# Performance work log

Hardware: AMD Instinct MI355X
Metric: run time of the kernel (lower is better)

Reference implementation:

```python
"""Hybrid decoder trunk: 4 layers, each with parallel head groups (Hymba-style).

Per layer (pre-RMSNorm everywhere, plain residual adds):
  x = x + 1/2 * SwiGLU_1(RMSNorm(x))                          (macaron half-step FFN)
  h = RMSNorm(x)
  [zA | q k v] = h @ W_in                                      (single combined projection)
  yA = causal chunked spatial gating unit (gMLP) on zA       (8 channel groups)
  yB = causal differential attention with ALiBi               (4 heads)
  x = x + concat(yA, yB) @ W_out                              (single output projection)
  x = x + 1/2 * SwiGLU_2(RMSNorm(x))                          (macaron half-step FFN)
Final RMSNorm.

Input  x: (BATCH, SEQ, D_MODEL) float32; per-layer weights stacked on a leading DEPTH axis.
Output  : (BATCH, SEQ, D_MODEL).
"""
import math
import jax, jax.numpy as jnp
from jax import lax

D_MODEL = 1024
BATCH = 8
SEQ = 2048
DEPTH = 4

D_FF = ((8 * D_MODEL // 3 + 255) // 256) * 256
MIX_WIDTH = D_MODEL
SGU_WIDTH = MIX_WIDTH // 2
SGU_GROUP_DIM = 64
SGU_GROUPS = SGU_WIDTH // SGU_GROUP_DIM
CHUNK = 128
DIFF_WIDTH = MIX_WIDTH - SGU_WIDTH
DIFF_V_DIM = 128
DIFF_QK_DIM = DIFF_V_DIM // 2
DIFF_HEADS = DIFF_WIDTH // DIFF_V_DIM
IN_COLS = 2 * SGU_WIDTH + 3 * DIFF_WIDTH
Q_BLOCK = 128
EPS = 1e-6
NEG_INF = -1e30


def rmsnorm(x, gain):
    x32 = x.astype(jnp.float32)
    y = x32 * lax.rsqrt(jnp.mean(x32 * x32, axis=-1, keepdims=True) + EPS)
    return (y * gain.astype(jnp.float32)).astype(x.dtype)


def swiglu(h, w_gate, w_up, w_down):
    return (jax.nn.silu(h @ w_gate) * (h @ w_up)) @ w_down


def alibi_slopes(n_heads):
    i = jnp.arange(1, n_heads + 1, dtype=jnp.float32)
    return jnp.exp2(-8.0 * i / n_heads)


def spatial_gating(z, norm_gain, w_s, b_s):
    """Causal chunked gMLP spatial gating unit.
    z: (B, S, 2*SGU_WIDTH) after GELU; norm_gain: (G, dg); w_s: (G, CHUNK, CHUNK); b_s: (G, CHUNK).
    returns (B, S, SGU_WIDTH) = u * (W_s norm(v) + b) within each 128-position chunk."""
    b, s, _ = z.shape
    nc = s // CHUNK
    u = z[..., :SGU_WIDTH].reshape(b, nc, CHUNK, SGU_GROUPS, SGU_GROUP_DIM)
    v = z[..., SGU_WIDTH:].reshape(b, s, SGU_GROUPS, SGU_GROUP_DIM)
    v = rmsnorm(v, norm_gain).reshape(b, nc, CHUNK, SGU_GROUPS, SGU_GROUP_DIM)
    causal = jnp.tril(jnp.ones((CHUNK, CHUNK), dtype=bool))
    w = jnp.where(causal[None], w_s, jnp.zeros_like(w_s))
    gate = jnp.einsum('gts,bcsgd->bctgd', w, v) + jnp.transpose(b_s)[None, None, :, :, None]
    return (u * gate).reshape(b, s, SGU_WIDTH)


def diff_attention(q, k, v, lam, slopes):
    """Causal differential attention with ALiBi on both maps.
    q, k: (B, S, H, 2d); v: (B, S, H, 2d); lam: scalar; slopes: (H,).
    returns (B, S, H, 2d)."""
    b, s, h, _ = q.shape
    nb = s // Q_BLOCK
    scale = DIFF_QK_DIM ** -0.5
    qh = jnp.transpose(q, (0, 2, 1, 3)) * scale
    kh = jnp.transpose(k, (0, 2, 1, 3))
    vh = jnp.transpose(v, (0, 2, 1, 3))
    k1, k2 = kh[..., :DIFF_QK_DIM], kh[..., DIFF_QK_DIM:]
    qb = qh.reshape(b, h, nb, Q_BLOCK, 2 * DIFF_QK_DIM).transpose(2, 0, 1, 3, 4)
    kpos = jnp.arange(s)

    def block(args):
        qblk, i = args
        qpos = i * Q_BLOCK + jnp.arange(Q_BLOCK)
        dist = qpos[:, None] - kpos[None, :]
        bias = -slopes[:, None, None] * dist.astype(jnp.float32)[None]
        causal = dist >= 0

        def probs(qq, kk):
            sc = jnp.einsum('bhqd,bhkd->bhqk', qq, kk).astype(jnp.float32) + bias
            sc = jnp.where(causal, sc, NEG_INF)
            return jax.nn.softmax(sc, axis=-1)

        p = probs(qblk[..., :DIFF_QK_DIM], k1) - lam * probs(qblk[..., DIFF_QK_DIM:], k2)
        return jnp.einsum('bhqk,bhkd->bhqd', p.astype(vh.dtype), vh)

    o = lax.map(block, (qb, jnp.arange(nb)))
    return o.transpose(1, 0, 3, 2, 4).reshape(b, s, h, DIFF_V_DIM)


def setup_inputs(seed: int = 0) -> dict:
    key = jax.random.key(seed)
    ks = jax.random.split(key, 24)
    f32 = jnp.float32

    def nrm(k, shape, scale):
        return jax.random.normal(k, shape, f32) * scale

    def gain(k, shape):
        return 1.0 + 0.02 * jax.random.normal(k, shape, f32)

    return {
        "x": jax.random.normal(ks[0], (BATCH, SEQ, D_MODEL), f32),
        "ffn1_norm": gain(ks[1], (DEPTH, D_MODEL)),
        "ffn1_w_gate": nrm(ks[2], (DEPTH, D_MODEL, D_FF), D_MODEL ** -0.5),
        "ffn1_w_up": nrm(ks[3], (DEPTH, D_MODEL, D_FF), D_MODEL ** -0.5),
        "ffn1_w_down": nrm(ks[4], (DEPTH, D_FF, D_MODEL), D_FF ** -0.5),
        "mix_norm": gain(ks[5], (DEPTH, D_MODEL)),
        "w_in": nrm(ks[6], (DEPTH, D_MODEL, IN_COLS), D_MODEL ** -0.5),
        "sgu_norm": gain(ks[7], (DEPTH, SGU_GROUPS, SGU_GROUP_DIM)),
        "sgu_w": nrm(ks[8], (DEPTH, SGU_GROUPS, CHUNK, CHUNK), 0.5 * CHUNK ** -0.5),
        "sgu_b": 1.0 + 0.01 * jax.random.normal(ks[9], (DEPTH, SGU_GROUPS, CHUNK), f32),
        "lambda_q1": nrm(ks[10], (DEPTH, DIFF_QK_DIM), 0.1),
        "lambda_k1": nrm(ks[11], (DEPTH, DIFF_QK_DIM), 0.1),
        "lambda_q2": nrm(ks[12], (DEPTH, DIFF_QK_DIM), 0.1),
        "lambda_k2": nrm(ks[13], (DEPTH, DIFF_QK_DIM), 0.1),
        "diff_subln": gain(ks[14], (DEPTH, DIFF_V_DIM)),
        "w_out": nrm(ks[15], (DEPTH, MIX_WIDTH, D_MODEL), MIX_WIDTH ** -0.5),
        "ffn2_norm": gain(ks[16], (DEPTH, D_MODEL)),
        "ffn2_w_gate": nrm(ks[17], (DEPTH, D_MODEL, D_FF), D_MODEL ** -0.5),
        "ffn2_w_up": nrm(ks[18], (DEPTH, D_MODEL, D_FF), D_MODEL ** -0.5),
        "ffn2_w_down": nrm(ks[19], (DEPTH, D_FF, D_MODEL), D_FF ** -0.5),
        "final_norm": gain(ks[20], (D_MODEL,)),
    }


def reference(x, ffn1_norm, ffn1_w_gate, ffn1_w_up, ffn1_w_down, mix_norm, w_in,
              sgu_norm, sgu_w, sgu_b, lambda_q1, lambda_k1, lambda_q2, lambda_k2,
              diff_subln, w_out, ffn2_norm, ffn2_w_gate, ffn2_w_up, ffn2_w_down,
              final_norm):
    b, s, _ = x.shape
    slopes = alibi_slopes(DIFF_HEADS)
    for l in range(DEPTH):
        x = x + 0.5 * swiglu(rmsnorm(x, ffn1_norm[l]), ffn1_w_gate[l], ffn1_w_up[l], ffn1_w_down[l])

        h = rmsnorm(x, mix_norm[l])
        proj = h @ w_in[l]
        z_a = jax.nn.gelu(proj[..., :2 * SGU_WIDTH], approximate=False)
        y_a = spatial_gating(z_a, sgu_norm[l], sgu_w[l], sgu_b[l])

        off = 2 * SGU_WIDTH
        q = proj[..., off:off + DIFF_WIDTH].reshape(b, s, DIFF_HEADS, DIFF_V_DIM)
        k = proj[..., off + DIFF_WIDTH:off + 2 * DIFF_WIDTH].reshape(b, s, DIFF_HEADS, DIFF_V_DIM)
        v = proj[..., off + 2 * DIFF_WIDTH:off + 3 * DIFF_WIDTH].reshape(b, s, DIFF_HEADS, DIFF_V_DIM)
        lam_init = 0.8 - 0.6 * math.exp(-0.3 * l)
        lam = (jnp.exp(jnp.sum(lambda_q1[l].astype(jnp.float32) * lambda_k1[l].astype(jnp.float32)))
               - jnp.exp(jnp.sum(lambda_q2[l].astype(jnp.float32) * lambda_k2[l].astype(jnp.float32)))
               + lam_init)
        o = diff_attention(q, k, v, lam, slopes)
        o = rmsnorm(o, diff_subln[l]) * (1.0 - lam_init)
        y_b = o.reshape(b, s, DIFF_WIDTH)

        x = x + jnp.concatenate([y_a, y_b], axis=-1) @ w_out[l]

        x = x + 0.5 * swiglu(rmsnorm(x, ffn2_norm[l]), ffn2_w_gate[l], ffn2_w_up[l], ffn2_w_down[l])
    return rmsnorm(x, final_norm)
```

## Files before the change

### kernel.hip

```cpp
#include <hip/hip_runtime.h>
#include <hip/hip_cooperative_groups.h>
#include <cstdio>
#include <cstdint>
namespace cg = cooperative_groups;
namespace pg8 {
#define PG8_LAS __attribute__((address_space(3)))
typedef unsigned short bf16_t;
typedef short bf16x8 __attribute__((ext_vector_type(8)));
typedef float f32x4 __attribute__((ext_vector_type(4)));
typedef unsigned u32x4 __attribute__((ext_vector_type(4)));
constexpr int BM = 256, BK = 64, HALF = 128, HTB = HALF * BK * 2  , STAGE_BYTES = 8 * HTB, NXCD = 8, WGM = 8;

__host__ __device__ __forceinline__ int lds_byte(int r, int c) { const int st = (r >> 4) * 2 + (c >> 5), rr = r & 15, cc = c & 31, ob = rr * 64 + cc * 2; return st * 1024 + (ob ^ (((ob >> 9) & 1) << 5)); }
__host__ __device__ __forceinline__ void stage_rc(int b, int& R, int& C) { const int st = b / 1024, sb = b % 1024, swz = sb ^ (((sb >> 9) & 1) << 5); R = (st >> 1) * 16 + swz / 64; C = (st & 1) * 32 + (swz % 64) / 2; }
__host__ __device__ __forceinline__ int perm32(int rho) { const int n = rho >> 4, i = rho & 15; return 8 * (i >> 2) + 4 * n + (i & 3); }

struct Unit { int pm, pn; };
struct Gemm { const bf16_t* A; const bf16_t* Bt; int M, N, K; };

struct StaticOrder {
    int nM, nN, nwg, G, c;
    __host__ __device__ void init(int M, int N, int G_, int c_) { nM = M / BM; nN = N / BM; nwg = nM * nN; G = G_; c = c_; }
    __host__ __device__ bool next(int i, Unit& u) const {
        const long L = (long)i * G + c; if (L >= nwg) return false;
// ... 5 lines not shown
    __device__ __forceinline__ void done(const Unit&) const {}
};

typedef float f32x2c_t __attribute__((ext_vector_type(2))); typedef __bf16 bf16x2c_t __attribute__((ext_vector_type(2)));
__device__ __forceinline__ unsigned cvt_pk_bf16(float lo, float hi) { f32x2c_t v = {lo, hi}; bf16x2c_t b = __builtin_convertvector(v, bf16x2c_t); return __builtin_bit_cast(unsigned, b); }
typedef float f32x2 __attribute__((ext_vector_type(2)));
__device__ __forceinline__ f32x2 gelu_pk(f32x2 v) {
    const f32x2 av = __builtin_elementwise_abs(v), d = av * 0.2316418882f + 1.0f;
    f32x2 t; t.x = __builtin_amdgcn_rcpf(d.x); t.y = __builtin_amdgcn_rcpf(d.y);
    f32x2 q = t * 0.5307027145f + (-0.7265760135f); q = q * t + 0.7107068705f; q = q * t + (-0.142248368f); q = q * t + 0.127414796f; q = q * t;
    const f32x2 s = (v * v) * (-0.72134752044f);
    f32x2 e; e.x = __builtin_amdgcn_exp2f(s.x); e.y = __builtin_amdgcn_exp2f(s.y);
    const f32x2 m = v * (q * e), r = v - m;
    f32x2 o; o.x = v.x < 0.f ? m.x : r.x; o.y = v.y < 0.f ? m.y : r.y; return o;
}

__device__ __forceinline__ unsigned short f2bf1(float f) { unsigned u = __builtin_bit_cast(unsigned, f); return (unsigned short)((u + 0x7fffu + ((u >> 16) & 1u)) >> 16); }
constexpr float RMS_EPS = 1e-6f;
__device__ __forceinline__ float xsum16(float v) { const auto r = __builtin_amdgcn_permlane16_swap(__builtin_bit_cast(unsigned, v), __builtin_bit_cast(unsigned, v), false, false); return __builtin_bit_cast(float, (unsigned)r[0]) + __builtin_bit_cast(float, (unsigned)r[1]); }
__device__ __forceinline__ float xsum32(float v) { const auto r = __builtin_amdgcn_permlane32_swap(__builtin_bit_cast(unsigned, v), __builtin_bit_cast(unsigned, v), false, false); return __builtin_bit_cast(float, (unsigned)r[0]) + __builtin_bit_cast(float, (unsigned)r[1]); }
__device__ __forceinline__ void row_rstd8(const float* rowss, int row0, int fq, float (&rsv)[2][4]) {
    f32x4 pv[2][4];
#pragma unroll
    for (int ai = 0; ai < 2; ++ai)
#pragma unroll
        for (int m = 0; m < 4; ++m) pv[ai][m] = *(const f32x4*)(rowss + (size_t)(row0 + ai * HALF + m * 16) * 16 + 4 * fq);
#pragma unroll
    for (int ai = 0; ai < 2; ++ai)
#pragma unroll
        for (int m = 0; m < 4; ++m) rsv[ai][m] = (pv[ai][m][0] + pv[ai][m][1]) + (pv[ai][m][2] + pv[ai][m][3]);
#pragma unroll
    for (int ai = 0; ai < 2; ++ai)
#pragma unroll
        for (int m = 0; m < 4; ++m) rsv[ai][m] = xsum16(rsv[ai][m]);
#pragma unroll
    for (int ai = 0; ai < 2; ++ai)
#pragma unroll
        for (int m = 0; m < 4; ++m) rsv[ai][m] = xsum32(rsv[ai][m]);
#pragma unroll
    for (int ai = 0; ai < 2; ++ai)
#pragma unroll
        for (int m = 0; m < 4; ++m) rsv[ai][m] = __builtin_amdgcn_rsqf(rsv[ai][m] * (1.0f / 1024.0f) + RMS_EPS);
}
__device__ __forceinline__ float row_rstd(const float* rowss, int row, int fq) {
    const f32x4 pv = *(const f32x4*)(rowss + (size_t)row * 16 + 4 * fq);
    float s = (pv[0] + pv[1]) + (pv[2] + pv[3]);
    s += __shfl_xor(s, 16); s += __shfl_xor(s, 32);
    return __builtin_amdgcn_rsqf(s * (1.0f / 1024.0f) + RMS_EPS);
}
struct EpiSwiglu {
    static constexpr bool PERM = true, AFTER_DRAIN = false;
    bf16_t* O; int ldo; const float* rowss;
    __device__ __forceinline__ void operator()(const f32x4 (&acc)[2][2][4][2], const Unit& u, int wr, int wc, int fr, int fq) const {
        const int row0 = u.pm * BM + wr * 64 + fr, col0 = u.pn * HALF + wc * 32 + 8 * fq;
        float rsv[2][4]; row_rstd8(rowss, row0, fq, rsv);
#pragma unroll
        for (int ai = 0; ai < 2; ++ai)
#pragma unroll
            for (int m = 0; m < 4; ++m) {
                const int row = row0 + ai * HALF + m * 16;
                const float rs = rsv[ai][m];
                float o[8]; const float rs2 = rs * rs, nrs = rs * -1.4426950408889634f;
#pragma unroll
                for (int n = 0; n < 2; ++n) {
                    const f32x4 t = (acc[ai][0][m][n] * acc[ai][1][m][n]) * rs2, ea = acc[ai][0][m][n] * nrs;
#pragma unroll
                    for (int e = 0; e < 4; ++e) o[n * 4 + e] = t[e] * __builtin_amdgcn_rcpf(1.0f + __builtin_amdgcn_exp2f(ea[e]));
                }
                u32x4 w; w.x = cvt_pk_bf16(o[0], o[1]); w.y = cvt_pk_bf16(o[2], o[3]); w.z = cvt_pk_bf16(o[4], o[5]); w.w = cvt_pk_bf16(o[6], o[7]);
                *(u32x4*)(O + (size_t)row * ldo + col0) = w;
            }
    }
};
struct EpiResid {
    static constexpr bool PERM = true, AFTER_DRAIN = false;
    const float* Xin; float* X; bf16_t* XB; float* rowss_next; float scale;
    __device__ __forceinline__ void operator()(const f32x4 (&acc)[2][2][4][2], const Unit& u, int wr, int wc, int fr, int fq) const {
        const int row0 = u.pm * BM + wr * 64 + fr, col0 = u.pn * BM + wc * 32 + 8 * fq;
#pragma unroll
        for (int ai = 0; ai < 2; ++ai)
#pragma unroll
          for (int mh = 0; mh < 2; ++mh) {
            f32x4 xv[2][2][2];
#pragma unroll
            for (int mm = 0; mm < 2; ++mm)
#pragma unroll
                for (int bj = 0; bj < 2; ++bj) {
                    const float* xi = Xin + (size_t)(row0 + ai * HALF + (2 * mh + mm) * 16) * 1024 + col0 + bj * HALF;
                    xv[mm][bj][0] = *(const f32x4*)xi; xv[mm][bj][1] = *(const f32x4*)(xi + 4);
                }
#pragma unroll
            for (int mm = 0; mm < 2; ++mm) {
                const int m = 2 * mh + mm;
                const int row = row0 + ai * HALF + m * 16;
                float ss = 0.f;
#pragma unroll
                for (int bj = 0; bj < 2; ++bj) {
                    float* xp = X + (size_t)row * 1024 + col0 + bj * HALF;
                    const f32x4 x0 = xv[mm][bj][0] + acc[ai][bj][m][0] * scale, x1 = xv[mm][bj][1] + acc[ai][bj][m][1] * scale;
                    *(f32x4*)xp = x0; *(f32x4*)(xp + 4) = x1;
                    ss += (x0[0] * x0[0] + x0[1] * x0[1]) + (x0[2] * x0[2] + x0[3] * x0[3]) + (x1[0] * x1[0] + x1[1] * x1[1]) + (x1[2] * x1[2] + x1[3] * x1[3]);
                    u32x4 w; w.x = cvt_pk_bf16(x0[0], x0[1]); w.y = cvt_pk_bf16(x0[2], x0[3]); w.z = cvt_pk_bf16(x1[0], x1[1]); w.w = cvt_pk_bf16(x1[2], x1[3]);
                    *(u32x4*)(XB + (size_t)row * 1024 + col0 + bj * HALF) = w;
                }
                ss = xsum32(xsum16(ss));
                if (fq == 0) rowss_next[(size_t)row * 16 + u.pn * 4 + wc] = ss;
            }
          }
    }
};
struct EpiWin {
    static constexpr bool PERM = true, AFTER_DRAIN = false;
    bf16_t *Z, *Q, *Kb, *Vt; const float* rowss; float qscale;
    __device__ __forceinline__ void operator()(const f32x4 (&acc)[2][2][4][2], const Unit& u, int wr, int wc, int fr, int fq) const {
        const int row0 = u.pm * BM + wr * 64 + fr, cw = wc * 32 + 8 * fq;
        float rsv[2][4]; row_rstd8(rowss, row0, fq, rsv);
#pragma unroll
        for (int ai = 0; ai < 2; ++ai)
#pragma unroll
            for (int m = 0; m < 4; ++m) {
                const int row = row0 + ai * HALF + m * 16;
                const float rs = rsv[ai][m];
                if (u.pn < 4) {
#pragma unroll
                    for (int bj = 0; bj < 2; ++bj) {
                        const f32x4 v0 = acc[ai][bj][m][0] * rs, v1 = acc[ai][bj][m][1] * rs;
                        const f32x2 a = gelu_pk((f32x2){v0[0], v0[1]}), b = gelu_pk((f32x2){v0[2], v0[3]}), c = gelu_pk((f32x2){v1[0], v1[1]}), d = gelu_pk((f32x2){v1[2], v1[3]});
                        u32x4 w; w.x = cvt_pk_bf16(a.x, a.y); w.y = cvt_pk_bf16(b.x, b.y); w.z = cvt_pk_bf16(c.x, c.y); w.w = cvt_pk_bf16(d.x, d.y);
                        *(u32x4*)(Z + (size_t)row * 1024 + u.pn * BM + bj * HALF + cw) = w;
                    }
                } else if (u.pn < 8) {
                    bf16_t* base = (u.pn < 6) ? Q : Kb; const float sc = (u.pn < 6) ? rs * qscale : rs; const int ct = (u.pn & 1) * BM;
#pragma unroll
                    for (int bj = 0; bj < 2; ++bj) {
                        const f32x4 v0 = acc[ai][bj][m][0] * sc, v1 = acc[ai][bj][m][1] * sc;
                        u32x4 w; w.x = cvt_pk_bf16(v0[0], v0[1]); w.y = cvt_pk_bf16(v0[2], v0[3]); w.z = cvt_pk_bf16(v1[0], v1[1]); w.w = cvt_pk_bf16(v1[2], v1[3]);
                        *(u32x4*)(base + (size_t)row * 512 + ct + bj * HALF + cw) = w;
                    }
                } else {
                    const int b = row >> 11, s = row & 2047;
#pragma unroll
                    for (int bj = 0; bj < 2; ++bj) {
                        const int h = 2 * (u.pn - 8) + bj;
                        bf16_t* vp = Vt + ((size_t)(b * 4 + h) * 128 + cw) * 2048 + s;
#pragma unroll
                        for (int n = 0; n < 2; ++n)
#pragma unroll
                            for (int e = 0; e < 4; ++e) vp[(size_t)(n * 4 + e) * 2048] = f2bf1(acc[ai][bj][m][n][e] * rs);
                    }
                }
            }
    }
};
template <class Epi, class Sched, bool ALIGN_EPI = false, bool SP2 = false>
__device__ __forceinline__ void gemm_phase(PG8_LAS unsigned char* lds, const Gemm g, const Sched& S, const Epi& E) {
    int tid_ = threadIdx.x; asm volatile("" : "+v"(tid_));
    const int tid = tid_, wid = __builtin_amdgcn_readfirstlane(tid >> 6), lane = tid & 63, wr = wid >> 2, wc = wid & 3, fr = lane & 15, fq = lane >> 4;
    const int K = g.K, nt = K / BK;
    unsigned voffA[2], voffB[2];
#pragma unroll
    for (int i = 0; i < 2; ++i) { int R, C; stage_rc(tid * 16 + i * 8192, R, C); const int Rb = Epi::PERM ? ((R & ~31) + perm32(R & 31)) : R;
        voffA[i] = (unsigned)(R * K + C) * 2u; voffB[i] = (unsigned)(Rb * K + C) * 2u; }
    const size_t kstep = (size_t)(BK * 2);
    const size_t hstep = (size_t)HALF * K * 2;
    const size_t tstep = 2 * hstep;
    const unsigned ldsw = (unsigned)wid * 1024u;
    const int aoff = lds_byte(wr * 64 + fr, fq * 8), boff = lds_byte(wc * 32 + fr, fq * 8);
#define PG8_SA(b, h) (((b) * 2 + (h)) * HTB)
#define PG8_SB(b, h) ((4 + (b) * 2 + (h)) * HTB)
#define PG8_STAGE(bufoff, gbase, voff) do { _Pragma("unroll") for (int _i = 0; _i < 2; ++_i) \
        __builtin_amdgcn_global_load_lds((const unsigned*)((const char*)(gbase) + (voff)[_i]), (PG8_LAS unsigned*)(lds + (bufoff) + ldsw + _i * 8192), 16, 0, 0); } while (0)
#define PG8_LDA(dst, b, h) do { _Pragma("unroll") for (int m = 0; m < 4; ++m) _Pragma("unroll") for (int k = 0; k < 2; ++k) dst[m][k] = *(const PG8_LAS bf16x8*)(lds + PG8_SA(b, h) + aoff + m * 2048 + k * 1024); } while (0)
#define PG8_LDB(dst, b, h) do { _Pragma("unroll") for (int n = 0; n < 2; ++n) _Pragma("unroll") for (int k = 0; k < 2; ++k) dst[n][k] = *(const PG8_LAS bf16x8*)(lds + PG8_SB(b, h) + boff + n * 2048 + k * 1024); } while (0)
#define PG8_MMA(ai, bj, At, Bt) do { __builtin_amdgcn_s_setprio(1); _Pragma("unroll") for (int m = 0; m < 4; ++m) _Pragma("unroll") for (int n = 0; n < 2; ++n) _Pragma("unroll") for (int k = 0; k < 2; ++k) \
        acc[ai][bj][m][n] = __builtin_amdgcn_mfma_f32_16x16x32_bf16(Bt[n][k], At[m][k], acc[ai][bj][m][n], 0, 0, 0); __builtin_amdgcn_s_setprio(0); } while (0)
#define PG8_WAIT_V(n) asm volatile("s_waitcnt vmcnt(" #n ")" ::: "memory")
#define PG8_WAIT_L(n) asm volatile("s_waitcnt lgkmcnt(" #n ")" ::: "memory")
#define PG8_BAR __builtin_amdgcn_s_barrier()
#define PG8_SCHED __builtin_amdgcn_sched_barrier(0)
    Unit cur, nxt; int ui = 0;
    if (!S.next(0, cur)) return;
    f32x4 acc[2][2][4][2];
#pragma unroll
    for (int a = 0; a < 2; ++a)
#pragma unroll
        for (int b = 0; b < 2; ++b)
#pragma unroll
            for (int m = 0; m < 4; ++m)
#pragma unroll
                for (int n = 0; n < 2; ++n) acc[a][b][m][n] = (f32x4){0.f, 0.f, 0.f, 0.f};
    bf16x8 At[4][2], B0[2][2], B1[2][2];
    const char* cA = (const char*)g.A + (size_t)cur.pm * tstep; const char* cB = (const char*)g.Bt + (size_t)cur.pn * tstep;
    S.a_ready(cur);
    if constexpr (SP2) {
        PG8_STAGE(PG8_SB(0, 0), cB, voffB); PG8_STAGE(PG8_SB(0, 1), cB + hstep, voffB); PG8_STAGE(PG8_SA(0, 0), cA, voffA); PG8_STAGE(PG8_SA(0, 1), cA + hstep, voffA);
        if (wr == 1) PG8_BAR;
        PG8_WAIT_V(2); PG8_BAR;
        PG8_STAGE(PG8_SB(1, 0), cB + kstep, voffB); PG8_STAGE(PG8_SA(1, 0), cA + kstep, voffA); PG8_STAGE(PG8_SB(1, 1), cB + hstep + kstep, voffB);
        PG8_WAIT_V(6); PG8_BAR;
    } else {
        PG8_STAGE(PG8_SB(0, 0), cB, voffB); PG8_STAGE(PG8_SA(0, 0), cA, voffA); PG8_STAGE(PG8_SB(0, 1), cB + hstep, voffB); PG8_STAGE(PG8_SA(0, 1), cA + hstep, voffA);
        if (wr == 1) PG8_BAR;
        PG8_WAIT_V(4); PG8_BAR;
        PG8_STAGE(PG8_SB(1, 0), cB + kstep, voffB); PG8_STAGE(PG8_SA(1, 0), cA + kstep, voffA); PG8_STAGE(PG8_SB(1, 1), cB + hstep + kstep, voffB);
        PG8_WAIT_V(6); PG8_BAR;
    }
    for (;;) {
        const bool has_next = S.next(ui + 1, nxt);
        const char* nA = has_next ? (const char*)g.A + (size_t)nxt.pm * tstep : cA; const char* nB = has_next ? (const char*)g.Bt + (size_t)nxt.pn * tstep : cB;
        for (int t = 0; t < nt; t += 2) {
            const bool last = (t == nt - 2);
            const char* a1 = cA + (size_t)(t + 1) * kstep;
            const char* a2 = last ? nA : cA + (size_t)(t + 2) * kstep; const char* b2 = last ? nB : cB + (size_t)(t + 2) * kstep;
            const char* a3 = a2 + kstep; const char* b3 = b2 + kstep;
            if (last && has_next) S.a_ready(nxt);
            if constexpr (SP2) {
            PG8_LDB(B0, 0, 0); PG8_LDB(B1, 0, 1); PG8_SCHED; PG8_LDA(At, 0, 0); PG8_STAGE(PG8_SA(1, 1), a1 + hstep, voffA);
            PG8_WAIT_V(8); PG8_WAIT_L(0); PG8_BAR; PG8_MMA(0, 0, At, B0); PG8_MMA(0, 1, At, B1); PG8_BAR; PG8_SCHED;
            PG8_LDA(At, 0, 1); PG8_STAGE(PG8_SB(0, 0), b2, voffB); PG8_STAGE(PG8_SB(0, 1), b2 + hstep, voffB); PG8_STAGE(PG8_SA(0, 0), a2, voffA);
            PG8_WAIT_V(8); PG8_WAIT_L(0); PG8_BAR; PG8_MMA(1, 0, At, B0); PG8_MMA(1, 1, At, B1); PG8_BAR; PG8_SCHED;
            PG8_LDB(B0, 1, 0); PG8_LDB(B1, 1, 1); PG8_SCHED; PG8_LDA(At, 1, 0); PG8_STAGE(PG8_SA(0, 1), a2 + hstep, voffA);
            PG8_WAIT_V(8); PG8_WAIT_L(0); PG8_BAR; PG8_MMA(0, 0, At, B0); PG8_MMA(0, 1, At, B1); PG8_BAR; PG8_SCHED;
            PG8_LDA(At, 1, 1); PG8_STAGE(PG8_SB(1, 0), b3, voffB); PG8_STAGE(PG8_SB(1, 1), b3 + hstep, voffB); PG8_STAGE(PG8_SA(1, 0), a3, voffA);
            PG8_WAIT_V(8); PG8_WAIT_L(0); PG8_BAR; PG8_MMA(1, 0, At, B0); PG8_MMA(1, 1, At, B1); PG8_BAR; PG8_SCHED;
            } else {
            PG8_LDB(B0, 0, 0); PG8_SCHED; PG8_LDA(At, 0, 0); PG8_STAGE(PG8_SA(1, 1), a1 + hstep, voffA);
            PG8_WAIT_L(8); PG8_BAR; PG8_WAIT_L(0); PG8_MMA(0, 0, At, B0); PG8_BAR; PG8_SCHED;
            PG8_LDB(B1, 0, 1); PG8_STAGE(PG8_SB(0, 0), b2, voffB);
            PG8_BAR; PG8_WAIT_L(0); PG8_MMA(0, 1, At, B1); PG8_BAR;
            PG8_LDA(At, 0, 1); PG8_STAGE(PG8_SA(0, 0), a2, voffA);
            PG8_BAR; PG8_WAIT_L(0); PG8_MMA(1, 0, At, B0); PG8_BAR; PG8_SCHED;
            PG8_STAGE(PG8_SB(0, 1), b2 + hstep, voffB);
            PG8_WAIT_V(6); PG8_BAR; PG8_MMA(1, 1, At, B1); PG8_BAR;
            PG8_LDB(B0, 1, 0); PG8_SCHED; PG8_LDA(At, 1, 0); PG8_STAGE(PG8_SA(0, 1), a2 + hstep, voffA);
            PG8_WAIT_L(8); PG8_BAR; PG8_WAIT_L(0); PG8_MMA(0, 0, At, B0); PG8_BAR; PG8_SCHED;
            PG8_LDB(B1, 1, 1); PG8_STAGE(PG8_SB(1, 0), b3, voffB);
            PG8_BAR; PG8_WAIT_L(0); PG8_MMA(0, 1, At, B1); PG8_BAR;
            PG8_LDA(At, 1, 1); PG8_STAGE(PG8_SA(1, 0), a3, voffA);
            PG8_BAR; PG8_WAIT_L(0); PG8_MMA(1, 0, At, B0); PG8_BAR; PG8_SCHED;
            PG8_STAGE(PG8_SB(1, 1), b3 + hstep, voffB);
            PG8_WAIT_V(6); PG8_BAR; PG8_MMA(1, 1, At, B1); PG8_BAR;
            }
        }
        if constexpr (ALIGN_EPI) { if (wr == 0) PG8_BAR; }
        if constexpr (!Epi::AFTER_DRAIN) { E(acc, cur, wr, wc, fr, fq); S.done(cur); }
        if (!has_next) break;
#pragma unroll
        for (int a = 0; a < 2; ++a)
#pragma unroll
            for (int b = 0; b < 2; ++b)
#pragma unroll
                for (int m = 0; m < 4; ++m)
#pragma unroll
                    for (int n = 0; n < 2; ++n) acc[a][b][m][n] = (f32x4){0.f, 0.f, 0.f, 0.f};
        cur = nxt; cA = nA; cB = nB; ++ui;
        if constexpr (ALIGN_EPI) { if (wr == 1) PG8_BAR; }
    }
    PG8_WAIT_V(0);
    if constexpr (!ALIGN_EPI) { if (wr == 0) PG8_BAR; }
    PG8_BAR;
    if constexpr (Epi::AFTER_DRAIN) { E.fused(acc, cur, wr, wc, fr, fq, lds, wid, lane); S.done(cur); }
#undef PG8_SA
#undef PG8_SB
#undef PG8_STAGE
#undef PG8_LDA
#undef PG8_LDB
#undef PG8_MMA
#undef PG8_WAIT_V
#undef PG8_WAIT_L
#undef PG8_BAR
#undef PG8_SCHED
}
}

#ifndef PROBE_MIX_REPS
#define PROBE_MIX_REPS 1
#endif
#ifndef PROBE_G1_REPS
#define PROBE_G1_REPS 1
#endif
#ifndef PROBE_G3_REPS
#define PROBE_G3_REPS 1
#endif
#ifndef PROBE_PRO_REPS
#define PROBE_PRO_REPS 1
#endif
#ifndef PROBE_BAR_REPS
#define PROBE_BAR_REPS 1
#endif
#ifndef PROBE_SGU_REPS
#define PROBE_SGU_REPS 1
#endif
#ifndef PROBE_ATT_REPS
#define PROBE_ATT_REPS 1
#endif
#define LAS __attribute__((address_space(3)))
using pg8::bf16_t; using pg8::bf16x8; using pg8::f32x4; using pg8::u32x4;
typedef float f32x16 __attribute__((ext_vector_type(16)));
typedef unsigned u32x2 __attribute__((ext_vector_type(2)));
constexpr int DM = 1024, NB = 8, SEQ = 2048, DEPTH = 4, M = NB * SEQ, DFF = 2816, NIN = 2560;
constexpr int NWAVES = 8, NTHREADS = 512;
constexpr int LDS_BYTES = 147456;
constexpr size_t SZ_WGU = (size_t)2 * DFF * DM * 2, SZ_WD = (size_t)DM * DFF * 2, SZ_WIN = (size_t)NIN * DM * 2, SZ_WOUT = (size_t)DM * DM * 2, SZ_SGUW = (size_t)8 * 128 * 128 * 2;
constexpr size_t LO_WGU1 = 0, LO_WD1 = LO_WGU1 + SZ_WGU, LO_WIN = LO_WD1 + SZ_WD, LO_WOUT = LO_WIN + SZ_WIN, LO_WGU2 = LO_WOUT + SZ_WOUT, LO_WD2 = LO_WGU2 + SZ_WGU, LO_SGUW = LO_WD2 + SZ_WD, L_STRIDE = LO_SGUW + SZ_SGUW;
constexpr size_t WS_W = 0, WS_X = WS_W + DEPTH * L_STRIDE, WS_XB = WS_X + (size_t)M * DM * 4, WS_RS = WS_XB + (size_t)M * DM * 2, WS_OV = WS_RS + (size_t)2 * M * 16 * 4;
constexpr size_t WS_ACT = WS_OV;
constexpr size_t WS_Z = WS_OV, WS_Q = WS_Z + (size_t)M * 1024 * 2, WS_K = WS_Q + (size_t)M * 512 * 2, WS_VT = WS_K + (size_t)M * 512 * 2, WS_Y = WS_VT + (size_t)M * 512 * 2;
constexpr size_t WS_CTL = WS_Y + (size_t)M * 1024 * 2, CTL_BYTES = 65536;
constexpr size_t WS_END = WS_CTL + CTL_BYTES;
static_assert(WS_ACT + (size_t)M * DFF * 2 <= WS_CTL, "overlay");
static_assert(L_STRIDE % 256 == 0 && WS_X % 256 == 0 && WS_OV % 256 == 0, "alignment");

__device__ __forceinline__ unsigned f2bf(float f) { unsigned u = __builtin_bit_cast(unsigned, f); return (u + 0x7fffu + ((u >> 16) & 1u)) >> 16; }
__device__ __forceinline__ unsigned pk2(float lo, float hi) { return f2bf(lo) | (f2bf(hi) << 16); }
typedef float f32x2_t __attribute__((ext_vector_type(2))); typedef __bf16 bf16x2_t __attribute__((ext_vector_type(2)));
__device__ __forceinline__ unsigned cvtpk(float lo, float hi) { f32x2_t v = {lo, hi}; bf16x2_t b = __builtin_convertvector(v, bf16x2_t); return __builtin_bit_cast(unsigned, b); }
__device__ __forceinline__ float bflo(unsigned w) { return __builtin_bit_cast(float, w << 16); }
__device__ __forceinline__ float bfhi(unsigned w) { return __builtin_bit_cast(float, w & 0xffff0000u); }
__device__ __forceinline__ float wave_sum(float v) {
#pragma unroll
    for (int o = 1; o < 64; o <<= 1) v += __shfl_xor(v, o);
    return v;
}
#define WG_BAR() do { asm volatile("s_waitcnt vmcnt(0) lgkmcnt(0)" ::: "memory"); __builtin_amdgcn_s_barrier(); asm volatile("" ::: "memory"); } while (0)

#define XB_TMO      128
#define XB_XCNT(j)  (256  + 64 * (j))
#define XB_XSUB(j)  (1280 + 64 * (j))
#define XB_XGEN(j)  (2304 + 64 * (j))
#define XB_TOP      3328
#define XB_TOPGEN   3392
#define XCD_BAR_WORDS 3456
#define XB_SPIN_CAP (1u << 22)

__device__ __forceinline__ unsigned xb_ld(unsigned* p)              { return __hip_atomic_load(p, __ATOMIC_RELAXED, __HIP_MEMORY_SCOPE_AGENT); }
__device__ __forceinline__ unsigned xb_add(unsigned* p, unsigned v) { return __hip_atomic_fetch_add(p, v, __ATOMIC_RELAXED, __HIP_MEMORY_SCOPE_AGENT); }
__device__ __forceinline__ unsigned xb_xcc_id() { return (unsigned)__builtin_amdgcn_s_getreg((3 << 11) | 20) & 0xFu; }
#define XB_SPIN(cond, bar) do { unsigned _sp = 0; while (cond) { __builtin_amdgcn_s_sleep(1); \
    if ((++_sp & 255u) == 0u) { if (xb_ld(&(bar)[XB_TMO])) break; if (_sp > XB_SPIN_CAP) { atomicAdd(&(bar)[XB_TMO], 1u); break; } } } } while (0)

struct XcdBarrier {
    unsigned* bar; unsigned x;
    volatile LAS unsigned* st;
};

__device__ __forceinline__ XcdBarrier xcd_barrier_post(unsigned* bar, volatile LAS unsigned* st) {
    XcdBarrier b; b.bar = bar; b.x = xb_xcc_id(); b.st = st;
    if (threadIdx.x == 0) (void)xb_add(&bar[XB_XCNT(b.x)], 1u);
// ... 244 lines not shown
    if (__any(need)) {
        const float delta = need ? mx : 0.f, f = (need && mset) ? __builtin_amdgcn_exp2f(-delta) : 1.0f;
        mref += delta; mset = mset || need; lrun *= f;
#pragma unroll
        for (int r = 0; r < 16; ++r) { p0[r] -= delta; p1[r] -= delta; }
#pragma unroll
        for (int c = 0; c < 4; ++c)
#pragma unroll
            for (int r = 0; r < 16; ++r) o[c][r] *= f;
    }
    float ps = 0.f;
#pragma unroll
    for (int r = 0; r < 16; ++r) { p0[r] = __builtin_amdgcn_exp2f(p0[r]); p1[r] = __builtin_amdgcn_exp2f(p1[r]); ps += p0[r] + p1[r]; }
    lrun += ps;
    u32x4 w;
    w.x = cvtpk(p0[0], p0[1]); w.y = cvtpk(p0[2], p0[3]); w.z = cvtpk(p0[4], p0[5]); w.w = cvtpk(p0[6], p0[7]); pf[0] = __builtin_bit_cast(bf16x8, w);
    w.x = cvtpk(p0[8], p0[9]); w.y = cvtpk(p0[10], p0[11]); w.z = cvtpk(p0[12], p0[13]); w.w = cvtpk(p0[14], p0[15]); pf[1] = __builtin_bit_cast(bf16x8, w);
    w.x = cvtpk(p1[0], p1[1]); w.y = cvtpk(p1[2], p1[3]); w.z = cvtpk(p1[4], p1[5]); w.w = cvtpk(p1[6], p1[7]); pf[2] = __builtin_bit_cast(bf16x8, w);
    w.x = cvtpk(p1[8], p1[9]); w.y = cvtpk(p1[10], p1[11]); w.z = cvtpk(p1[12], p1[13]); w.w = cvtpk(p1[14], p1[15]); pf[3] = __builtin_bit_cast(bf16x8, w);
}
__device__ __forceinline__ void attn_pv(const LAS unsigned char* sb, int r32, int hi, const bf16x8 (&pf)[4], f32x16 (&o)[4]) {
    using namespace att;
    const LAS unsigned char* vp = sb + 2 * K_BYTES + r32 * KSTR + hi * 16;
#pragma unroll
    for (int kq = 0; kq < 4; ++kq) {
        bf16x8 vf[4];
#pragma unroll
        for (int c = 0; c < 4; ++c) vf[c] = *(const LAS bf16x8*)(vp + c * 32 * KSTR + kq * 32);
        __builtin_amdgcn_sched_barrier(0);
        __builtin_amdgcn_s_setprio(1);
#pragma unroll
        for (int c = 0; c < 4; ++c) o[c] = __builtin_amdgcn_mfma_f32_32x32x16_bf16(vf[c], pf[kq], o[c], 0, 0, 0);
        __builtin_amdgcn_s_setprio(0);
        __builtin_amdgcn_sched_barrier(0);
    }
}
__device__ __forceinline__ void attn_step(const LAS unsigned char* sb, const LAS unsigned char* sb_prev, int kt, int qb, int qabs, int qmax_w, int map, int pir, int r32, int hi, float cb, const bf16x8 (&qf)[4],
                                          f32x16 (&o)[4], float& mref, float& lrun, bool& mset, bf16x8 (&pf)[4], bool& pend) {
    const bool have = 64 * kt <= qmax_w;
    f32x16 p0, p1;
    if (pend) attn_pv(sb_prev, r32, hi, pf, o);
    pend = false;
    if (have) {
        attn_scores(sb, kt, qabs, map, pir, hi, cb, mref, qf, p0, p1);
        attn_softmax(kt, qb, qabs, hi, p0, p1, o, mref, lrun, mset, pf);
        if (map == 0) attn_pv(sb, r32, hi, pf, o); else pend = true;
    }
}
#define LBAR() do { asm volatile("s_waitcnt lgkmcnt(0)" ::: "memory"); __builtin_amdgcn_s_barrier(); asm volatile("" ::: "memory"); } while (0)
__device__ __forceinline__ void attn_unit(LAS unsigned char* lds, const bf16_t* Q, const bf16_t* Kg, const bf16_t* Vt, bf16_t* Y, int b, int h, int qb, float cb, float lam, const float* subgain, float outscale) {
    using namespace att;
    int tid_ = threadIdx.x; asm volatile("" : "+v"(tid_));
    const int tid = tid_, lane = tid & 63, wid = __builtin_amdgcn_readfirstlane(tid >> 6), map = wid >> 2, g = wid & 3, r32 = lane & 31, hi = lane >> 5;
    const size_t rowbase = (size_t)b * SEQ; const int q0 = qb * 128, qabs = q0 + 32 * g + r32;
    const int nt = 2 * qb + 2;
    const int krow = tid >> 4, kch = tid & 15, vrow = tid >> 3, vch = tid & 7;
    const bf16_t* kg = Kg + (rowbase + krow) * 512 + h * 128 + kch * 8;
    const bf16_t* vg = Vt + ((size_t)(b * 4 + h) * 128 + vrow) * 2048 + vch * 8;
    const int klds = (kch >> 3) * K_BYTES + krow * KSTR + (kch & 7) * 16, vlds = 2 * K_BYTES + vrow * KSTR + vch * 16;
    u32x4 Ak0, Ak1, Av0, Av1, Bk0, Bk1, Bv0, Bv1;
#define ATT_GLOAD(S, j) do { const int kt_ = (nt - 1 - (j)) > 0 ? (nt - 1 - (j)) : 0; \
                              S##k0 = *(const u32x4*)(kg + (size_t)kt_ * 64 * 512); S##k1 = *(const u32x4*)(kg + (size_t)kt_ * 64 * 512 + 32 * 512); \
                              S##v0 = *(const u32x4*)(vg + kt_ * 64); S##v1 = *(const u32x4*)(vg + kt_ * 64 + (size_t)64 * 2048); } while (0)
#define ATT_LSTORE(S, sb_) do { *(LAS u32x4*)((sb_) + klds) = S##k0; *(LAS u32x4*)((sb_) + klds + 32 * KSTR) = S##k1; \
                                *(LAS u32x4*)((sb_) + vlds) = S##v0; *(LAS u32x4*)((sb_) + vlds + 64 * KSTR) = S##v1; } while (0)
    bf16x8 qf[4];
    { const bf16_t* qp = Q + (rowbase + qabs) * 512 + h * 128 + map * 64 + hi * 8;
#pragma unroll
      for (int d0 = 0; d0 < 4; ++d0) qf[d0] = *(const bf16x8*)(qp + d0 * 16); }
    ATT_GLOAD(A, 0); ATT_GLOAD(B, 1);
    __builtin_amdgcn_s_waitcnt(0x0F74);
    f32x16 o[4];
#pragma unroll
    for (int c = 0; c < 4; ++c)
#pragma unroll
        for (int r = 0; r < 16; ++r) o[c][r] = 0.f;
    float mref = 0.f, lrun = 0.f; bool mset = false, pend = false;
    bf16x8 pf[4];
#pragma unroll
    for (int i = 0; i < 4; ++i) pf[i] = (bf16x8){0, 0, 0, 0, 0, 0, 0, 0};
    const int pir = (r32 & 19) | ((r32 & 4) << 1) | ((r32 & 8) >> 1);
    const int qmax_w = q0 + 32 * g + 31;
    LAS unsigned char* s_prev = lds + 2 * STAGE; LAS unsigned char* s_cur = lds; LAS unsigned char* s_next = lds + STAGE;
#define ATT_ROT() do { LAS unsigned char* t_ = s_prev; s_prev = s_cur; s_cur = s_next; s_next = t_; } while (0)
    ATT_LSTORE(A, s_cur); LBAR();
    for (int j = 0; j < nt; j += 2) {
        ATT_GLOAD(A, j + 2);
        attn_step(s_cur, s_prev, nt - 1 - j, qb, qabs, qmax_w, map, pir, r32, hi, cb, qf, o, mref, lrun, mset, pf, pend);
        ATT_LSTORE(B, s_next); LBAR(); ATT_ROT();
        ATT_GLOAD(B, j + 3);
        attn_step(s_cur, s_prev, nt - 2 - j, qb, qabs, qmax_w, map, pir, r32, hi, cb, qf, o, mref, lrun, mset, pf, pend);
        ATT_LSTORE(A, s_next); LBAR(); ATT_ROT();
    }
    if (map == 1 && pend) attn_pv(s_prev, r32, hi, pf, o);
    LBAR();
#undef ATT_ROT
#undef ATT_GLOAD
#undef ATT_LSTORE
    const float ltot = lrun + __shfl_xor(lrun, 32), inv = 1.0f / ltot;
    LAS float* comb = (LAS float*)(lds + COMB_OFF) + g * 4096 + r32;
    if (map == 1) {
        const float f = lam * inv;
#pragma unroll
        for (int c = 0; c < 4; ++c)
#pragma unroll
            for (int r = 0; r < 16; ++r) comb[(32 * c + (r & 3) + 8 * (r >> 2) + 4 * hi) * 32] = o[c][r] * f;
    }
    f32x4 gn[16];
#pragma unroll
    for (int c = 0; c < 4; ++c)
#pragma unroll
        for (int j = 0; j < 4; ++j) gn[c * 4 + j] = *(const f32x4*)(subgain + 32 * c + 8 * j + 4 * hi);
    LBAR();
    if (map == 0) {
        float ss = 0.f;
#pragma unroll
        for (int c = 0; c < 4; ++c)
#pragma unroll
            for (int r = 0; r < 16; ++r) { const float v = o[c][r] * inv - comb[(32 * c + (r & 3) + 8 * (r >> 2) + 4 * hi) * 32]; o[c][r] = v; ss += v * v; }
        ss += __shfl_xor(ss, 32);
        const float rstd = __builtin_amdgcn_rsqf(ss * (1.0f / 128.0f) + 1e-6f) * outscale;
        bf16_t* yp = Y + (rowbase + qabs) * 1024 + 512 + h * 128 + 4 * hi;
#pragma unroll
        for (int c = 0; c < 4; ++c)
#pragma unroll
            for (int j = 0; j < 4; ++j) {
                const f32x4 gq = gn[c * 4 + j];
                u32x2 w; w.x = cvtpk(o[c][4 * j + 0] * rstd * gq[0], o[c][4 * j + 1] * rstd * gq[1]); w.y = cvtpk(o[c][4 * j + 2] * rstd * gq[2], o[c][4 * j + 3] * rstd * gq[3]);
                *(u32x2*)(yp + 32 * c + 8 * j) = w;
            }
    }
    LBAR();
}

__global__ void __launch_bounds__(NTHREADS, 2) hybrid_fwd(Args a) {
    extern __shared__ __attribute__((aligned(16))) unsigned char lds_raw[];
    LAS unsigned char* lds = (LAS unsigned char*)lds_raw;
    cg::grid_group grid = cg::this_grid();
    const int G = gridDim.x, bx = blockIdx.x, vcu = (G % 8 == 0) ? (bx % 8) * (G / 8) + bx / 8 : bx;
    unsigned char* ws = a.ws;
    if (threadIdx.x < 16) ((LAS unsigned*)(lds + LDS_BYTES - 64))[threadIdx.x] = 0u;
    __syncthreads();
    const XcdBarrier bar = xcd_barrier_post((unsigned*)(ws + WS_CTL), (volatile LAS unsigned*)(lds + LDS_BYTES - 64));
    float* X = (float*)(ws + WS_X); bf16_t* XB = (bf16_t*)(ws + WS_XB); float* RS = (float*)(ws + WS_RS);
    bf16_t* ACT = (bf16_t*)(ws + WS_ACT); bf16_t* Zb = (bf16_t*)(ws + WS_Z); bf16_t* Qb = (bf16_t*)(ws + WS_Q); bf16_t* Kb = (bf16_t*)(ws + WS_K); bf16_t* Vtb = (bf16_t*)(ws + WS_VT); bf16_t* Yb = (bf16_t*)(ws + WS_Y);

#ifndef NO_PRO
    for (int rep_ = 0; rep_ < PROBE_PRO_REPS; ++rep_) { int t_ = threadIdx.x; asm volatile("" : "+v"(t_)); prologue(a, lds, vcu, G, __builtin_amdgcn_readfirstlane(t_ >> 6), t_ & 63); }
#endif
    grid.sync();
    xcd_barrier(bar);

#pragma unroll 1
    for (int st = 0; st < 3 * DEPTH; ++st) {
        const int l = st / 3, sub = st - 3 * l;
        unsigned char* wl = ws + WS_W + (size_t)l * L_STRIDE;
        const float* rs_in = RS + (size_t)(st & 1) * M * 16; float* rs_out = RS + (size_t)((st + 1) & 1) * M * 16;
        if (sub != 1) {
            for (int rep_ = 0; rep_ < PROBE_G1_REPS; ++rep_) {
                pg8::Gemm gm{XB, (const bf16_t*)(wl + (sub ? LO_WGU2 : LO_WGU1)), M, 2 * DFF, DM}; pg8::StaticOrder S; S.init(M, 2 * DFF, G, bx);
                pg8::EpiSwiglu E{ACT, DFF, rs_in};
#ifndef NO_G1
                pg8::gemm_phase<pg8::EpiSwiglu, pg8::StaticOrder, true, true>(lds, gm, S, E);
#endif
                int cl_ = 0, s0_ = 0, s1_ = 0;
                if (G == 256 && bx >= 128 && slot_range(l, sub ? 2 : 0, cl_, s0_, s1_)) {
                    int t_ = threadIdx.x; asm volatile("" : "+v"(t_));
                    convert_items(a, lds, cl_, s0_, s1_, (bx - 128) * NWAVES + __builtin_amdgcn_readfirstlane(t_ >> 6), 128 * NWAVES, __builtin_amdgcn_readfirstlane(t_ >> 6), t_ & 63);
                }
            }
            for (int rb_ = 0; rb_ < PROBE_BAR_REPS; ++rb_) xcd_barrier(bar);
            {
                pg8::Gemm gm{ACT, (const bf16_t*)(wl + (sub ? LO_WD2 : LO_WD1)), M, DM, DFF}; pg8::StaticOrder S; S.init(M, DM, G, bx);
                pg8::EpiResid E{st == 0 ? a.in[I_X] : (const float*)X, X, XB, rs_out, 0.5f};
#ifndef NO_G2
                pg8::gemm_phase<pg8::EpiResid, pg8::StaticOrder, true, true>(lds, gm, S, E);
#endif
            }
            for (int rb_ = 0; rb_ < PROBE_BAR_REPS; ++rb_) xcd_barrier(bar);
        } else {
            for (int rep_ = 0; rep_ < PROBE_G3_REPS; ++rep_) {
                pg8::Gemm gm{XB, (const bf16_t*)(wl + LO_WIN), M, NIN, DM}; pg8::StaticOrder S; S.init(M, NIN, G, bx);
                pg8::EpiWin E{Zb, Qb, Kb, Vtb, rs_in, 0.125f * 1.4426950408889634f};
#ifndef NO_G3
                pg8::gemm_phase<pg8::EpiWin, pg8::StaticOrder, true, true>(lds, gm, S, E);
#endif
                int cl_ = 0, s0_ = 0, s1_ = 0;
                if (G == 256 && bx >= 128 && slot_range(l, 1, cl_, s0_, s1_)) {
                    int t_ = threadIdx.x; asm volatile("" : "+v"(t_));
                    convert_items(a, lds, cl_, s0_, s1_, (bx - 128) * NWAVES + __builtin_amdgcn_readfirstlane(t_ >> 6), 128 * NWAVES, __builtin_amdgcn_readfirstlane(t_ >> 6), t_ & 63);
                }
            }
            for (int rb_ = 0; rb_ < PROBE_BAR_REPS; ++rb_) xcd_barrier(bar);
            for (int rep_ = 0; rep_ < PROBE_MIX_REPS; ++rep_) {
                const bf16_t* sw = (const bf16_t*)(wl + LO_SGUW);
                for (int rs_ = 0; rs_ < PROBE_SGU_REPS; ++rs_)
                for (int ui = vcu; ui < NB * 16 * 8; ui += G) {
                    const int g = ui & 7, c = (ui >> 3) & 15, b = ui >> 7;
#ifndef NO_SGU
                    sgu_unit(lds, Zb, sw + (size_t)g * 128 * 128, a.in[I_SGUN] + (size_t)l * 512 + g * 64, a.in[I_SGUB] + (size_t)l * 1024 + g * 128, Yb, b, c, g);
#endif
                }
                int t_ = threadIdx.x; asm volatile("" : "+v"(t_)); const int lane = t_ & 63;
                float lam_init = 0.8f - 0.6f * expf(-0.3f * (float)l);
                const float d1 = wave_sum(a.in[I_LQ1][l * 64 + lane] * a.in[I_LK1][l * 64 + lane]), d2 = wave_sum(a.in[I_LQ2][l * 64 + lane] * a.in[I_LK2][l * 64 + lane]);
                const float lam = expf(d1) - expf(d2) + lam_init;
                for (int ra_ = 0; ra_ < PROBE_ATT_REPS; ++ra_)
                for (int pi = vcu; pi < NB * 4 * 8; pi += G) {
                    const int bh = pi >> 3, s = pi & 7, b = bh >> 2, h = bh & 3;
                    const float cb = exp2f(-2.0f * (float)(h + 1)) * 1.4426950408889634f;
#pragma unroll 1
                    for (int i = 0; i < 2; ++i)
                    {
#ifndef NO_ATT
                        attn_unit(lds, Qb, Kb, Vtb, Yb, b, h, i ? 15 - s : s, cb, lam, a.in[I_SUBLN] + (size_t)l * 128, 1.0f - lam_init);
#endif
                    }
                }
            }
            for (int rb_ = 0; rb_ < PROBE_BAR_REPS; ++rb_) xcd_barrier(bar);
            {
                pg8::Gemm gm{Yb, (const bf16_t*)(wl + LO_WOUT), M, DM, DM}; pg8::StaticOrder S; S.init(M, DM, G, bx);
                pg8::EpiResid E{X, X, XB, rs_out, 1.0f};
#ifndef NO_G4
                pg8::gemm_phase<pg8::EpiResid, pg8::StaticOrder, true, true>(lds, gm, S, E);
#endif
            }
            for (int rb_ = 0; rb_ < PROBE_BAR_REPS; ++rb_) xcd_barrier(bar);
        }
    }
    {
        int t_ = threadIdx.x; asm volatile("" : "+v"(t_)); const int lane = t_ & 63, wave = __builtin_amdgcn_readfirstlane(t_ >> 6);
        const float* rs = RS; const float* fg = a.in[I_FINN];
        const int gw = vcu * NWAVES + wave, NGW = G * NWAVES;
        f32x4 gn[4];
#pragma unroll
        for (int j = 0; j < 4; ++j) gn[j] = *((const f32x4*)fg + lane + 64 * j);
        for (int m0 = 2 * gw; m0 < M; m0 += 2 * NGW) {
            f32x4 pv[2][4], xv[2][4];
#pragma unroll
            for (int q = 0; q < 2; ++q)
#pragma unroll
                for (int j = 0; j < 4; ++j) { pv[q][j] = *(const f32x4*)(rs + (size_t)(m0 + q) * 16 + 4 * j); xv[q][j] = ((const f32x4*)(X + (size_t)(m0 + q) * DM) + lane)[64 * j]; }
#pragma unroll
            for (int q = 0; q < 2; ++q) {
                float sq = 0.f;
#pragma unroll
                for (int j = 0; j < 4; ++j) sq += (pv[q][j][0] + pv[q][j][1]) + (pv[q][j][2] + pv[q][j][3]);
                const float r = __builtin_amdgcn_rsqf(sq * (1.0f / 1024.0f) + 1e-6f);
                f32x4* orow = (f32x4*)(a.out + (size_t)(m0 + q) * DM) + lane;
#pragma unroll
                for (int j = 0; j < 4; ++j) orow[64 * j] = xv[q][j] * r * gn[j];
            }
        }
    }
}

extern "C" void kernel_launch(void* const* d_in, const int* in_sizes, int n_in, void* d_out, int out_size, void* d_ws, size_t ws_size, hipStream_t stream) {
    static int grid = 0;
    if (grid == 0) {
        if (n_in != 21 || out_size != M * DM || ws_size < WS_END) { fprintf(stderr, "kernel_launch: unexpected problem (n_in %d, out %d, ws %zu, need %zu)\n", n_in, out_size, ws_size, (size_t)WS_END); grid = -1; return; }
        int dev = 0, cus = 0, per_cu = 0;
        hipGetDevice(&dev); hipDeviceGetAttribute(&cus, hipDeviceAttributeMultiprocessorCount, dev);
        if (hipFuncSetAttribute((const void*)hybrid_fwd, hipFuncAttributeMaxDynamicSharedMemorySize, LDS_BYTES) != hipSuccess) { fprintf(stderr, "kernel_launch: hipFuncSetAttribute failed\n"); grid = -1; return; }
        if (hipOccupancyMaxActiveBlocksPerMultiprocessor(&per_cu, (const void*)hybrid_fwd, NTHREADS, LDS_BYTES) != hipSuccess || per_cu < 1) { fprintf(stderr, "kernel_launch: occupancy query says %d\n", per_cu); per_cu = 1; }
        (void)hipGetLastError();
        grid = cus * per_cu;
    }
    if (grid < 0) return;
    if (hipMemsetAsync((unsigned char*)d_ws + WS_CTL, 0, CTL_BYTES, stream) != hipSuccess) { fprintf(stderr, "kernel_launch: memset failed\n"); return; }
    Args a{};
    for (int i = 0; i < 21; ++i) a.in[i] = (const float*)d_in[i];
    a.out = (float*)d_out; a.ws = (unsigned char*)d_ws;
    void* args[] = {&a};
    hipError_t e = hipLaunchCooperativeKernel((const void*)hybrid_fwd, dim3(grid), dim3(NTHREADS), args, LDS_BYTES, stream);
    if (e != hipSuccess) fprintf(stderr, "cooperative launch failed: %s (grid %d)\n", hipGetErrorString(e), grid);
}
```

Before: 3.385 ms.

## Prefetch next GEMM's first weight tile into LDS before grid barriers

Adds a helper that issues async global-to-LDS loads of the first K-tile of the next GEMM's weight matrix before each cross-XCD barrier, and lets gemm_phase skip its own initial B staging when that prefetch was done. This aims to hide the weight-load latency of each GEMM prologue behind barrier wait time, since weights do not depend on the previous phase. It also rewrites the final RMSNorm loop to process one row per wave instead of two. The scheme depends on the prefetched LDS region staying untouched across the barrier and on the wait counts in the prologue still covering the in-flight loads.

```diff
diff --git a/kernel.hip b/kernel.hip
--- a/kernel.hip
+++ b/kernel.hip
@@ -181,8 +181,24 @@
             }
     }
 };
+__device__ __forceinline__ void gemm_pre_b(PG8_LAS unsigned char* lds, const bf16_t* Bt, int M, int N, int K, int G, int c) {
+    int tid_ = threadIdx.x; asm volatile("" : "+v"(tid_));
+    const int tid = tid_, wid = __builtin_amdgcn_readfirstlane(tid >> 6);
+    StaticOrder S; S.init(M, N, G, c); Unit u;
+    if (!S.next(0, u)) return;
+    unsigned voffB[2];
+#pragma unroll
+    for (int i = 0; i < 2; ++i) { int R, C; stage_rc(tid * 16 + i * 8192, R, C); const int Rb = (R & ~31) + perm32(R & 31); voffB[i] = (unsigned)(Rb * K + C) * 2u; }
+    const size_t hstep = (size_t)HALF * K * 2, tstep = 2 * hstep; const unsigned ldsw = (unsigned)wid * 1024u;
+    const char* cB = (const char*)Bt + (size_t)u.pn * tstep;
+#pragma unroll
+    for (int h = 0; h < 2; ++h)
+#pragma unroll
+        for (int i = 0; i < 2; ++i)
+            __builtin_amdgcn_global_load_lds((const unsigned*)(cB + h * hstep + voffB[i]), (PG8_LAS unsigned*)(lds + (4 + h) * HTB + ldsw + i * 8192), 16, 0, 0);
+}
 template <class Epi, class Sched, bool ALIGN_EPI = false, bool SP2 = false>
-__device__ __forceinline__ void gemm_phase(PG8_LAS unsigned char* lds, const Gemm g, const Sched& S, const Epi& E) {
+__device__ __forceinline__ void gemm_phase(PG8_LAS unsigned char* lds, const Gemm g, const Sched& S, const Epi& E, bool pre_b = false) {
     int tid_ = threadIdx.x; asm volatile("" : "+v"(tid_));
     const int tid = tid_, wid = __builtin_amdgcn_readfirstlane(tid >> 6), lane = tid & 63, wr = wid >> 2, wc = wid & 3, fr = lane & 15, fq = lane >> 4;
     const int K = g.K, nt = K / BK;
@@ -222,7 +238,8 @@
     const char* cA = (const char*)g.A + (size_t)cur.pm * tstep; const char* cB = (const char*)g.Bt + (size_t)cur.pn * tstep;
     S.a_ready(cur);
     if constexpr (SP2) {
-        PG8_STAGE(PG8_SB(0, 0), cB, voffB); PG8_STAGE(PG8_SB(0, 1), cB + hstep, voffB); PG8_STAGE(PG8_SA(0, 0), cA, voffA); PG8_STAGE(PG8_SA(0, 1), cA + hstep, voffA);
+        if (!pre_b) { PG8_STAGE(PG8_SB(0, 0), cB, voffB); PG8_STAGE(PG8_SB(0, 1), cB + hstep, voffB); }
+        PG8_STAGE(PG8_SA(0, 0), cA, voffA); PG8_STAGE(PG8_SA(0, 1), cA + hstep, voffA);
         if (wr == 1) PG8_BAR;
         PG8_WAIT_V(2); PG8_BAR;
         PG8_STAGE(PG8_SB(1, 0), cB + kstep, voffB); PG8_STAGE(PG8_SA(1, 0), cA + kstep, voffA); PG8_STAGE(PG8_SB(1, 1), cB + hstep + kstep, voffB);
@@ -773,6 +790,7 @@
     xcd_barrier(bar);
 
 #pragma unroll 1
+#define PRE_B(BT, NN, KK) do { __syncthreads(); pg8::gemm_pre_b(lds, (const bf16_t*)(BT), M, (NN), (KK), G, bx); } while (0)
     for (int st = 0; st < 3 * DEPTH; ++st) {
         const int l = st / 3, sub = st - 3 * l;
         unsigned char* wl = ws + WS_W + (size_t)l * L_STRIDE;
@@ -782,7 +800,7 @@
                 pg8::Gemm gm{XB, (const bf16_t*)(wl + (sub ? LO_WGU2 : LO_WGU1)), M, 2 * DFF, DM}; pg8::StaticOrder S; S.init(M, 2 * DFF, G, bx);
                 pg8::EpiSwiglu E{ACT, DFF, rs_in};
 #ifndef NO_G1
-                pg8::gemm_phase<pg8::EpiSwiglu, pg8::StaticOrder, true, true>(lds, gm, S, E);
+                pg8::gemm_phase<pg8::EpiSwiglu, pg8::StaticOrder, true, true>(lds, gm, S, E, st != 0);
 #endif
                 int cl_ = 0, s0_ = 0, s1_ = 0;
                 if (G == 256 && bx >= 128 && slot_range(l, sub ? 2 : 0, cl_, s0_, s1_)) {
@@ -790,13 +808,17 @@
                     convert_items(a, lds, cl_, s0_, s1_, (bx - 128) * NWAVES + __builtin_amdgcn_readfirstlane(t_ >> 6), 128 * NWAVES, __builtin_amdgcn_readfirstlane(t_ >> 6), t_ & 63);
                 }
             }
+            if (st != 0) PRE_B(wl + (sub ? LO_WD2 : LO_WD1), DM, DFF);
             for (int rb_ = 0; rb_ < PROBE_BAR_REPS; ++rb_) xcd_barrier(bar);
             {
                 pg8::Gemm gm{ACT, (const bf16_t*)(wl + (sub ? LO_WD2 : LO_WD1)), M, DM, DFF}; pg8::StaticOrder S; S.init(M, DM, G, bx);
                 pg8::EpiResid E{st == 0 ? a.in[I_X] : (const float*)X, X, XB, rs_out, 0.5f};
 #ifndef NO_G2
-                pg8::gemm_phase<pg8::EpiResid, pg8::StaticOrder, true, true>(lds, gm, S, E);
-#endif
+                pg8::gemm_phase<pg8::EpiResid, pg8::StaticOrder, true, true>(lds, gm, S, E, st != 0);
+#endif
+            }
+            if (st + 1 < 3 * DEPTH) {
+                if (sub == 0) PRE_B(wl + LO_WIN, NIN, DM); else PRE_B(ws + WS_W + (size_t)(l + 1) * L_STRIDE + LO_WGU1, 2 * DFF, DM);
             }
             for (int rb_ = 0; rb_ < PROBE_BAR_REPS; ++rb_) xcd_barrier(bar);
         } else {
@@ -804,7 +826,7 @@
                 pg8::Gemm gm{XB, (const bf16_t*)(wl + LO_WIN), M, NIN, DM}; pg8::StaticOrder S; S.init(M, NIN, G, bx);
                 pg8::EpiWin E{Zb, Qb, Kb, Vtb, rs_in, 0.125f * 1.4426950408889634f};
 #ifndef NO_G3
-                pg8::gemm_phase<pg8::EpiWin, pg8::StaticOrder, true, true>(lds, gm, S, E);
+                pg8::gemm_phase<pg8::EpiWin, pg8::StaticOrder, true, true>(lds, gm, S, E, true);
 #endif
                 int cl_ = 0, s0_ = 0, s1_ = 0;
                 if (G == 256 && bx >= 128 && slot_range(l, 1, cl_, s0_, s1_)) {
@@ -839,17 +861,20 @@
                     }
                 }
             }
+            PRE_B(wl + LO_WOUT, DM, DM);
             for (int rb_ = 0; rb_ < PROBE_BAR_REPS; ++rb_) xcd_barrier(bar);
             {
                 pg8::Gemm gm{Yb, (const bf16_t*)(wl + LO_WOUT), M, DM, DM}; pg8::StaticOrder S; S.init(M, DM, G, bx);
                 pg8::EpiResid E{X, X, XB, rs_out, 1.0f};
 #ifndef NO_G4
-                pg8::gemm_phase<pg8::EpiResid, pg8::StaticOrder, true, true>(lds, gm, S, E);
-#endif
-            }
+                pg8::gemm_phase<pg8::EpiResid, pg8::StaticOrder, true, true>(lds, gm, S, E, true);
+#endif
+            }
+            PRE_B(wl + LO_WGU2, 2 * DFF, DM);
             for (int rb_ = 0; rb_ < PROBE_BAR_REPS; ++rb_) xcd_barrier(bar);
         }
     }
+#undef PRE_B
     {
         int t_ = threadIdx.x; asm volatile("" : "+v"(t_)); const int lane = t_ & 63, wave = __builtin_amdgcn_readfirstlane(t_ >> 6);
         const float* rs = RS; const float* fg = a.in[I_FINN];
@@ -857,22 +882,14 @@
         f32x4 gn[4];
 #pragma unroll
         for (int j = 0; j < 4; ++j) gn[j] = *((const f32x4*)fg + lane + 64 * j);
-        for (int m0 = 2 * gw; m0 < M; m0 += 2 * NGW) {
-            f32x4 pv[2][4], xv[2][4];
-#pragma unroll
-            for (int q = 0; q < 2; ++q)
-#pragma unroll
-                for (int j = 0; j < 4; ++j) { pv[q][j] = *(const f32x4*)(rs + (size_t)(m0 + q) * 16 + 4 * j); xv[q][j] = ((const f32x4*)(X + (size_t)(m0 + q) * DM) + lane)[64 * j]; }
-#pragma unroll
-            for (int q = 0; q < 2; ++q) {
-                float sq = 0.f;
-#pragma unroll
-                for (int j = 0; j < 4; ++j) sq += (pv[q][j][0] + pv[q][j][1]) + (pv[q][j][2] + pv[q][j][3]);
-                const float r = __builtin_amdgcn_rsqf(sq * (1.0f / 1024.0f) + 1e-6f);
-                f32x4* orow = (f32x4*)(a.out + (size_t)(m0 + q) * DM) + lane;
-#pragma unroll
-                for (int j = 0; j < 4; ++j) orow[64 * j] = xv[q][j] * r * gn[j];
-            }
+        for (int m = gw; m < M; m += NGW) {
+            float sq = 0.f;
+#pragma unroll
+            for (int q4 = 0; q4 < 4; ++q4) { const f32x4 pv = *(const f32x4*)(rs + (size_t)m * 16 + 4 * q4); sq += (pv[0] + pv[1]) + (pv[2] + pv[3]); }
+            const float r = __builtin_amdgcn_rsqf(sq * (1.0f / 1024.0f) + 1e-6f);
+            const f32x4* xr = (const f32x4*)(X + (size_t)m * DM) + lane; f32x4* orow = (f32x4*)(a.out + (size_t)m * DM) + lane;
+#pragma unroll
+            for (int j = 0; j < 4; ++j) orow[64 * j] = xr[64 * j] * r * gn[j];
         }
     }
 }
```

Result: no change. 3.378 ms (-0.2%).
